# Kernel optimization log

Measured on AMD Instinct MI355X. Metric: run time of the kernel, lower is better.

## Reference

```python
"""Hybrid bidirectional encoder trunk: DEPTH post-norm DeepNorm layers.

Token-mixing sub-layer: one combined input projection whose output columns are
partitioned into three parallel head groups that all read the same input:
  * Hyena order-2 gated long convolution (512 channels, 8 groups x 64): centred
    width-3 short conv on (v, x1, x2), bidirectional implicit filters of length
    SEQ from a Sin-FFN over sinusoidal position features times an exponential
    decay window, applied by FFT with zero padding to 2L;
  * differential attention (4 heads, q/k halves of dim 64, values of dim 128,
    rotary theta=10000 on the full q/k head dim, learned lambda, per-head RMS
    sub-norm, swept over 128-query blocks);
  * memory cross-attention (4 heads of dim 128) into 256 memory tokens.
Group outputs are concatenated (1536) and mapped by one output projection:
  x <- LayerNorm(alpha * x + mix(x)).
Channel sub-layer: gated MLP with a centred width-3 depthwise conv between the
up-projection and the SiLU gate:  x <- LayerNorm(alpha * x + ffn(x)).

Inputs: x (BATCH, SEQ, D_MODEL), mem (BATCH, 256, D_MODEL), per-layer weights
stacked on a leading DEPTH axis.  Output: (BATCH, SEQ, D_MODEL).
"""
import math
import jax
import jax.numpy as jnp
from jax import lax

D_MODEL = 1024
BATCH = 16
SEQ = 2048
DEPTH = 1

MEM_TOKENS = 256
HYENA_WIDTH = 512
HYENA_ORDER = 2
FILTER_EMB = 33
FILTER_HIDDEN = 64
FILTER_OUT_SCALE = 0.1
HYENA_TARGET = 1e-2
HYENA_FAST_DECAY_PCT = 0.3
HYENA_SLOW_DECAY_PCT = 1.5
HYENA_MIN_DECAY = math.log(HYENA_TARGET) / HYENA_FAST_DECAY_PCT
HYENA_MAX_DECAY = math.log(HYENA_TARGET) / HYENA_SLOW_DECAY_PCT
DIFF_HEADS = 4
DIFF_HEAD_DIM = 64
DIFF_WIDTH = DIFF_HEADS * 2 * DIFF_HEAD_DIM
MEM_HEADS = 4
MEM_HEAD_DIM = 128
MEM_WIDTH = MEM_HEADS * MEM_HEAD_DIM
MIX_WIDTH = HYENA_WIDTH + DIFF_WIDTH + MEM_WIDTH
IN_WIDTH = 3 * HYENA_WIDTH + 3 * DIFF_WIDTH + MEM_WIDTH
D_FF = 2816
SHORT_CONV = 3
ROPE_THETA = 10000.0
Q_BLOCK = 128
LN_EPS = 1e-5
RMS_EPS = 1e-5
DEEPNORM_ALPHA = (2.0 * DEPTH) ** 0.25
DEEPNORM_BETA = (8.0 * DEPTH) ** -0.25


def layer_norm(x, g, b):
    xf = x.astype(jnp.float32)
    mu = jnp.mean(xf, axis=-1, keepdims=True)
    xc = xf - mu
    var = jnp.mean(xc * xc, axis=-1, keepdims=True)
    return (xc * lax.rsqrt(var + LN_EPS) * g.astype(jnp.float32) + b.astype(jnp.float32)).astype(x.dtype)


def dwconv3(x, w, b):
    xp = jnp.pad(x, ((0, 0), (1, 1), (0, 0)))
    return xp[:, :-2] * w[0] + xp[:, 1:-1] * w[1] + xp[:, 2:] * w[2] + b


def rope_tables(seq_len, dim):
    inv_freq = ROPE_THETA ** (-jnp.arange(0, dim, 2, dtype=jnp.float32) / dim)
    ang = jnp.arange(seq_len, dtype=jnp.float32)[:, None] * inv_freq[None, :]
    ang = jnp.concatenate([ang, ang], axis=-1)
    return jnp.cos(ang), jnp.sin(ang)


def apply_rope(t, cos, sin):
    half = t.shape[-1] // 2
    tf = t.astype(jnp.float32)
    rot = jnp.concatenate([-tf[..., half:], tf[..., :half]], axis=-1)
    return (tf * cos + rot * sin).astype(t.dtype)


def hyena_filter_spectrum(seq_len, w1, b1, freq, w2, b2, w3):
    '''rfft of the bidirectional implicit filters laid out on 2L points: (L+1, ORDER, C).'''
    f32 = jnp.float32
    t = jnp.linspace(0.0, 1.0, seq_len, dtype=f32)[:, None]
    bands = (FILTER_EMB - 1) // 2
    fr = jnp.linspace(1e-4, bands - 1, bands, dtype=f32)[None, :]
    w = 2.0 * math.pi * jnp.arange(seq_len, dtype=f32)[:, None] / seq_len
    z = jnp.concatenate([t, jnp.cos(fr * w), -jnp.sin(fr * w)], axis=-1)
    freq = freq.astype(f32)
    h = jnp.sin(freq * (z @ w1.astype(f32) + b1.astype(f32)))
    h = jnp.sin(freq * (h @ w2.astype(f32) + b2.astype(f32)))
    h = h @ w3.astype(f32)
    deltas = jnp.abs(jnp.linspace(HYENA_MIN_DECAY, HYENA_MAX_DECAY, HYENA_WIDTH, dtype=f32))
    decay = jnp.exp(-t * deltas[None, :])
    h = h.reshape(seq_len, HYENA_ORDER, 2, HYENA_WIDTH) * decay[:, None, None, :]
    h_fwd, h_bwd = h[:, :, 0], h[:, :, 1]
    k = jnp.concatenate([h_fwd, jnp.zeros_like(h_fwd[:1]), h_bwd[:0:-1]], axis=0)
    return jnp.fft.rfft(k, axis=0)


def fft_long_conv(z, k_f, bias):
    L = z.shape[1]
    z_f = jnp.fft.rfft(z, n=2 * L, axis=1)
    y = jnp.fft.irfft(z_f * k_f[None], n=2 * L, axis=1)[:, :L]
    return y + z * bias


def hyena_mixer(u, conv_w, conv_b, k_f, bias):
    u = dwconv3(u, conv_w, conv_b).astype(jnp.float32)
    v, x1, x2 = jnp.split(u, 3, axis=-1)
    bias = bias.astype(jnp.float32)
    z = x1 * fft_long_conv(v, k_f[:, 0], bias[0])
    z = x2 * fft_long_conv(z, k_f[:, 1], bias[1])
    return z


def diff_attention(q, k, v, lam_params, subln_g, lambda_init):
    B, S = q.shape[0], q.shape[1]
    d = DIFF_HEAD_DIM
    cos, sin = rope_tables(S, d)
    q = apply_rope(jnp.transpose(q, (0, 2, 3, 1, 4)), cos, sin)
    k = apply_rope(jnp.transpose(k, (0, 2, 3, 1, 4)), cos, sin)
    v = jnp.transpose(v, (0, 2, 1, 3))
    lp = lam_params.astype(jnp.float32)
    lam = jnp.exp(jnp.sum(lp[0] * lp[1])) - jnp.exp(jnp.sum(lp[2] * lp[3])) + lambda_init
    scale = d ** -0.5
    n_blk = S // Q_BLOCK
    q_blocks = jnp.moveaxis(q.reshape(B, DIFF_HEADS, 2, n_blk, Q_BLOCK, d), 3, 0)

    def attend(q_blk):
        s = jnp.einsum('bhcqd,bhckd->bhcqk', q_blk, k).astype(jnp.float32) * scale
        p = jax.nn.softmax(s, axis=-1)
        a = p[:, :, 0] - lam * p[:, :, 1]
        return jnp.einsum('bhqk,bhke->bhqe', a.astype(v.dtype), v)

    o = lax.map(attend, q_blocks)
    o = jnp.moveaxis(o, 0, 2).reshape(B, DIFF_HEADS, S, 2 * d)
    of = o.astype(jnp.float32)
    of = of * lax.rsqrt(jnp.mean(of * of, axis=-1, keepdims=True) + RMS_EPS)
    of = of * subln_g.astype(jnp.float32) * (1.0 - lambda_init)
    return jnp.transpose(of, (0, 2, 1, 3)).reshape(B, S, DIFF_WIDTH).astype(v.dtype)


def memory_attention(q, mem, w_kv):
    B, S = q.shape[0], q.shape[1]
    M = mem.shape[1]
    q = q.reshape(B, S, MEM_HEADS, MEM_HEAD_DIM)
    kv = mem @ w_kv
    k, v = jnp.split(kv, 2, axis=-1)
    k = k.reshape(B, M, MEM_HEADS, MEM_HEAD_DIM)
    v = v.reshape(B, M, MEM_HEADS, MEM_HEAD_DIM)
    s = jnp.einsum('bshd,bmhd->bhsm', q, k).astype(jnp.float32) * (MEM_HEAD_DIM ** -0.5)
    p = jax.nn.softmax(s, axis=-1)
    o = jnp.einsum('bhsm,bmhd->bshd', p.astype(v.dtype), v)
    return o.reshape(B, S, MEM_WIDTH)


def setup_inputs(seed: int = 0) -> dict:
    key = jax.random.key(seed)
    ks = jax.random.split(key, 24)
    f32 = jnp.float32

    def nrm(k, shape, scale):
        return jax.random.normal(k, shape, f32) * scale

    L = DEPTH
    return {
        'x': nrm(ks[0], (BATCH, SEQ, D_MODEL), 1.0),
        'mem': nrm(ks[1], (BATCH, MEM_TOKENS, D_MODEL), 1.0),
        'w_in': nrm(ks[2], (L, D_MODEL, IN_WIDTH), D_MODEL ** -0.5),
        'hy_conv_w': nrm(ks[3], (L, SHORT_CONV, 3 * HYENA_WIDTH), SHORT_CONV ** -0.5),
        'hy_conv_b': nrm(ks[4], (L, 3 * HYENA_WIDTH), 0.02),
        'hy_w1': nrm(ks[5], (L, FILTER_EMB, FILTER_HIDDEN), FILTER_EMB ** -0.5),
        'hy_b1': nrm(ks[6], (L, FILTER_HIDDEN), 0.1),
        'hy_freq': 1.0 + nrm(ks[7], (L, FILTER_HIDDEN), 0.1),
        'hy_w2': nrm(ks[8], (L, FILTER_HIDDEN, FILTER_HIDDEN), FILTER_HIDDEN ** -0.5),
        'hy_b2': nrm(ks[9], (L, FILTER_HIDDEN), 0.1),
        'hy_w3': nrm(ks[10], (L, FILTER_HIDDEN, 2 * HYENA_ORDER * HYENA_WIDTH), FILTER_OUT_SCALE * FILTER_HIDDEN ** -0.5),
        'hy_bias': nrm(ks[11], (L, HYENA_ORDER, HYENA_WIDTH), 0.5),
        'diff_lambda': nrm(ks[12], (L, 4, DIFF_HEAD_DIM), 0.1),
        'diff_subln_g': 1.0 + nrm(ks[13], (L, 2 * DIFF_HEAD_DIM), 0.02),
        'mem_w_kv': nrm(ks[14], (L, D_MODEL, 2 * MEM_WIDTH), D_MODEL ** -0.5),
        'w_out': nrm(ks[15], (L, MIX_WIDTH, D_MODEL), DEEPNORM_BETA * MIX_WIDTH ** -0.5),
        'ln1_g': 1.0 + nrm(ks[16], (L, D_MODEL), 0.02),
        'ln1_b': nrm(ks[17], (L, D_MODEL), 0.02),
        'ffn_w_up': nrm(ks[18], (L, D_MODEL, 2 * D_FF), D_MODEL ** -0.5),
        'ffn_conv_w': nrm(ks[19], (L, SHORT_CONV, 2 * D_FF), SHORT_CONV ** -0.5),
        'ffn_conv_b': nrm(ks[20], (L, 2 * D_FF), 0.02),
        'ffn_w_down': nrm(ks[21], (L, D_FF, D_MODEL), DEEPNORM_BETA * D_FF ** -0.5),
        'ln2_g': 1.0 + nrm(ks[22], (L, D_MODEL), 0.02),
        'ln2_b': nrm(ks[23], (L, D_MODEL), 0.02),
    }


def reference(x, mem, w_in, hy_conv_w, hy_conv_b, hy_w1, hy_b1, hy_freq, hy_w2, hy_b2, hy_w3,
              hy_bias, diff_lambda, diff_subln_g, mem_w_kv, w_out, ln1_g, ln1_b,
              ffn_w_up, ffn_conv_w, ffn_conv_b, ffn_w_down, ln2_g, ln2_b):
    B, S = x.shape[0], x.shape[1]
    s1 = 3 * HYENA_WIDTH
    s2 = s1 + DIFF_WIDTH
    s3 = s2 + DIFF_WIDTH
    s4 = s3 + DIFF_WIDTH
    for l in range(DEPTH):
        lambda_init = 0.8 - 0.6 * math.exp(-0.3 * l)
        proj = x @ w_in[l]
        hy_u, dq, dk, dv, mq = jnp.split(proj, [s1, s2, s3, s4], axis=-1)
        k_f = hyena_filter_spectrum(S, hy_w1[l], hy_b1[l], hy_freq[l], hy_w2[l], hy_b2[l], hy_w3[l])
        y_h = hyena_mixer(hy_u, hy_conv_w[l], hy_conv_b[l], k_f, hy_bias[l]).astype(x.dtype)
        y_d = diff_attention(dq.reshape(B, S, DIFF_HEADS, 2, DIFF_HEAD_DIM),
                             dk.reshape(B, S, DIFF_HEADS, 2, DIFF_HEAD_DIM),
                             dv.reshape(B, S, DIFF_HEADS, 2 * DIFF_HEAD_DIM),
                             diff_lambda[l], diff_subln_g[l], lambda_init)
        y_m = memory_attention(mq, mem, mem_w_kv[l])
        mix = jnp.concatenate([y_h, y_d, y_m], axis=-1) @ w_out[l]
        x = layer_norm(DEEPNORM_ALPHA * x + mix, ln1_g[l], ln1_b[l])
        h = dwconv3(x @ ffn_w_up[l], ffn_conv_w[l], ffn_conv_b[l])
        g, u = jnp.split(h, 2, axis=-1)
        y = (jax.nn.silu(g) * u) @ ffn_w_down[l]
        x = layer_norm(DEEPNORM_ALPHA * x + y, ln2_g[l], ln2_b[l])
    return x
```

## Files before the change

### kernel.hip

```cpp
#include <hip/hip_runtime.h>
#include <hip/hip_cooperative_groups.h>
#include <cstdio>
#include <cstdint>
namespace cg = cooperative_groups;
#define LAS __attribute__((address_space(3)))
namespace pg8 {
#define PG8_LAS __attribute__((address_space(3)))
typedef unsigned short bf16_t;
typedef short bf16x8 __attribute__((ext_vector_type(8)));
typedef float f32x4 __attribute__((ext_vector_type(4)));
typedef unsigned u32x4 __attribute__((ext_vector_type(4)));
constexpr int BM = 256, BK = 64, HALF = 128, HTB = HALF * BK * 2  , STAGE_BYTES = 8 * HTB, NXCD = 8, WGM = 8;

__host__ __device__ __forceinline__ int lds_byte(int r, int c) { const int st = (r >> 4) * 2 + (c >> 5), rr = r & 15, cc = c & 31, ob = rr * 64 + cc * 2; return st * 1024 + (ob ^ (((ob >> 9) & 1) << 5)); }
__host__ __device__ __forceinline__ void stage_rc(int b, int& R, int& C) { const int st = b / 1024, sb = b % 1024, swz = sb ^ (((sb >> 9) & 1) << 5); R = (st >> 1) * 16 + swz / 64; C = (st & 1) * 32 + (swz % 64) / 2; }
__host__ __device__ __forceinline__ int perm32(int rho) { const int n = rho >> 4, i = rho & 15; return 8 * (i >> 2) + 4 * n + (i & 3); }

struct Unit { int pm, pn; };
struct Gemm { const bf16_t* A; const bf16_t* Bt; int M, N, K; };

struct StaticOrder {
    int nM, nN, nwg, G, c;
    __host__ __device__ void init(int M, int N, int G_, int c_) { nM = M / BM; nN = N / BM; nwg = nM * nN; G = G_; c = c_; }
    __host__ __device__ bool next(int i, Unit& u) const {
// ... 151 lines not shown
constexpr size_t WS_STAT = 29 * MiB + 524288;
constexpr size_t WS_XB   = 30 * MiB;
constexpr size_t WS_X1B  = 30 * MiB;
constexpr size_t WS_HTD  = 94 * MiB;
constexpr size_t WS_MEMB = 110 * MiB;
constexpr size_t WS_QKM  = 118 * MiB;
constexpr size_t WS_HT   = 214 * MiB;
constexpr size_t WS_KMEM = 342 * MiB;
constexpr size_t WS_VMT  = 346 * MiB;
constexpr size_t WS_KF   = 350 * MiB;
constexpr size_t WS_MIX  = 382 * MiB;
constexpr size_t WS_HH   = 96 * MiB;
constexpr size_t WS_ACT  = 272 * MiB;
constexpr size_t WS_BAR  = 478 * MiB;
constexpr size_t WS_CNT  = 478 * MiB + 16384;
constexpr size_t WS_XG   = 478 * MiB + 65536;
constexpr size_t WS_END  = 478 * MiB + 65536 + 2 * MiB;

__device__ __forceinline__ unsigned pk2(float lo, float hi) { unsigned r; asm volatile("v_cvt_pk_bf16_f32 %0, %1, %2" : "=v"(r) : "v"(lo), "v"(hi)); return r; }
__device__ __forceinline__ float bf2f(bf16_t v) { return __uint_as_float((unsigned)v << 16); }
__device__ __forceinline__ float lo2f(unsigned v) { return __uint_as_float(v << 16); }
__device__ __forceinline__ float hi2f(unsigned v) { return __uint_as_float(v & 0xffff0000u); }
#define LDS_WAIT() asm volatile("s_waitcnt lgkmcnt(0)" ::: "memory")

#ifndef FFT_HOST
#define FFT_FN __device__ __forceinline__
#define FFT_SYNC() __syncthreads()
typedef float cplx __attribute__((ext_vector_type(2)));
typedef LAS cplx* fftbuf_t;
FFT_FN float cos2pi(float r) { return __builtin_amdgcn_cosf(r); }
FFT_FN float sin2pi(float r) { return __builtin_amdgcn_sinf(r); }
#endif
FFT_FN cplx mk2(float x, float y) { cplx r; r.x = x; r.y = y; return r; }
FFT_FN cplx cadd(cplx a, cplx b) { return mk2(a.x + b.x, a.y + b.y); }
FFT_FN cplx csub(cplx a, cplx b) { return mk2(a.x - b.x, a.y - b.y); }
FFT_FN cplx cmul(cplx a, cplx b) { return mk2(a.x * b.x - a.y * b.y, a.x * b.y + a.y * b.x); }
template <bool INV> FFT_FN cplx muli(cplx a) { return INV ? mk2(-a.y, a.x) : mk2(a.y, -a.x); }
FFT_FN int padi(int i) { return i + (i >> 3); }

template <bool INV> FFT_FN void dft8(cplx (&v)[8]) {
    const float R = 0.70710678118654752f;
    const cplx a0 = cadd(v[0], v[4]), a1 = csub(v[0], v[4]), a2 = cadd(v[2], v[6]), a3 = muli<INV>(csub(v[2], v[6]));
    const cplx a4 = cadd(v[1], v[5]), a5 = csub(v[1], v[5]), a6 = cadd(v[3], v[7]), a7 = muli<INV>(csub(v[3], v[7]));
    const cplx b0 = cadd(a0, a2), b2 = csub(a0, a2), b1 = cadd(a1, a3), b3 = csub(a1, a3);
    const cplx b4 = cadd(a4, a6), b6 = muli<INV>(csub(a4, a6));
    const cplx t5 = cadd(a5, a7), t7 = csub(a5, a7);
// ... 93 lines not shown
    __device__ __forceinline__ void operator()(const f32x4 (&acc)[2][2][4][2], const pg8::Unit& u, int wr, int wc, int fr, int fq) const {
        const int row0 = u.pm * 256 + wr * 64 + fr, col0 = u.pn * 256 + wc * 32 + 8 * fq;
        const bool rot = u.pn < 4;
#pragma unroll
        for (int ai = 0; ai < 2; ++ai)
#pragma unroll
            for (int m = 0; m < 4; ++m) { const int row = row0 + ai * 128 + m * 16; bf16_t* rowp = O + (size_t)row * MIXW + col0;
#pragma unroll
                for (int bj = 0; bj < 2; ++bj) { f32x4 v0 = acc[ai][bj][m][0], v1 = acc[ai][bj][m][1];
                    if (rot) { const int pos = row & (SEQ - 1), i0 = ((col0 + bj * 128) & 63) >> 1;
                        const f32x4* rp = (const f32x4*)(rope + pos * 32 + i0); const f32x4 r0 = rp[0], r1 = rp[1];
                        f32x4 o0, o1;
                        o0[0] = v0[0] * r0[0] - v0[1] * r0[1]; o0[1] = v0[1] * r0[0] + v0[0] * r0[1];
                        o0[2] = v0[2] * r0[2] - v0[3] * r0[3]; o0[3] = v0[3] * r0[2] + v0[2] * r0[3];
                        o1[0] = v1[0] * r1[0] - v1[1] * r1[1]; o1[1] = v1[1] * r1[0] + v1[0] * r1[1];
                        o1[2] = v1[2] * r1[2] - v1[3] * r1[3]; o1[3] = v1[3] * r1[2] + v1[2] * r1[3];
                        v0 = o0; v1 = o1; }
                    u32x4 w; w.x = pk2(v0[0], v0[1]); w.y = pk2(v0[2], v0[3]); w.z = pk2(v1[0], v1[1]); w.w = pk2(v1[2], v1[3]);
                    *(u32x4*)(rowp + bj * 128) = w; } }
    }
};
constexpr int XCH_OFF = 131072 + 1024;
__device__ __forceinline__ void stat_put(LAS cplx* ST, int rowl, int wc, int fq, float s1, float s2, bool first) {
    s1 += __shfl_xor(s1, 16); s2 += __shfl_xor(s2, 16); s1 += __shfl_xor(s1, 32); s2 += __shfl_xor(s2, 32);
    if (fq == 0) { LAS cplx* p = ST + rowl * 4 + wc; cplx v; v.x = s1; v.y = s2; if (!first) { const cplx o = *p; v.x += o.x; v.y += o.y; } *p = v; }
}
struct EpiRes {
    static constexpr bool PERM = false, AFTER_DRAIN = false;
    const float* X; float* O; LAS unsigned char* lds; mutable int ecnt;
    __device__ __forceinline__ void operator()(const f32x4 (&acc)[2][2][4][2], const pg8::Unit& u, int wr, int wc, int fr, int fq) const {
        const int row0 = u.pm * 256 + wr * 64 + fr, col0 = u.pn * 256 + wc * 32 + 4 * fq;
        LAS cplx* ST = (LAS cplx*)(lds + XCH_OFF) + (ecnt & 1) * 1024; const bool first = true; ++ecnt;
#pragma unroll
        for (int ai = 0; ai < 2; ++ai) {
            f32x4 xv[4][2][2];
#pragma unroll
            for (int m = 0; m < 4; ++m)
#pragma unroll
                for (int bj = 0; bj < 2; ++bj)
#pragma unroll
                    for (int n = 0; n < 2; ++n) xv[m][bj][n] = *(const f32x4*)(X + (size_t)(row0 + ai * 128 + m * 16) * DM + col0 + bj * 128 + 16 * n);
            asm volatile("" ::: "memory");
#pragma unroll
            for (int m = 0; m < 4; ++m) { float s1 = 0.f, s2 = 0.f;
#pragma unroll
                for (int bj = 0; bj < 2; ++bj)
#pragma unroll
// ... 13 lines not shown
#pragma unroll
        for (int ai = 0; ai < 2; ++ai)
#pragma unroll
            for (int bj = 0; bj < 2; ++bj) {
                f32x4 rv[4][2], gv[2], bv[2]; float2 st[4];
#pragma unroll
                for (int m = 0; m < 4; ++m) { const int row = row0 + ai * 128 + m * 16; st[m] = stat[row];
#pragma unroll
                    for (int n = 0; n < 2; ++n) rv[m][n] = *(const f32x4*)(R + (size_t)row * DM + col0 + bj * 128 + 16 * n); }
#pragma unroll
                for (int n = 0; n < 2; ++n) { gv[n] = *(const f32x4*)(g + col0 + bj * 128 + 16 * n); bv[n] = *(const f32x4*)(b + col0 + bj * 128 + 16 * n); }
                asm volatile("" ::: "memory");
#pragma unroll
                for (int m = 0; m < 4; ++m) { float s1 = 0.f, s2 = 0.f;
#pragma unroll
                    for (int n = 0; n < 2; ++n) { const f32x4 x1 = (rv[m][n] - st[m].x) * st[m].y * gv[n] + bv[n]; const f32x4 o = acc[ai][bj][m][n] + x1 * ALPHA;
                        *(f32x4*)(O + (size_t)(row0 + ai * 128 + m * 16) * DM + col0 + bj * 128 + 16 * n) = o;
                        s1 += (o[0] + o[1]) + (o[2] + o[3]); s2 += (o[0] * o[0] + o[1] * o[1]) + (o[2] * o[2] + o[3] * o[3]); }
                    stat_put(ST, ai * 128 + wr * 64 + m * 16 + fr, wc, fq, s1, s2, first && bj == 0); }
            }
    }
};
template <int MODE> struct EpiLn {
    static constexpr bool PERM = false, AFTER_DRAIN = true;
    const float* RES; float* OF; bf16_t* OB; const float* g; const float* b; unsigned long long* XG; unsigned* CNT;
    __device__ __forceinline__ void operator()(const f32x4 (&)[2][2][4][2], const pg8::Unit&, int, int, int, int) const {}
    __device__ __forceinline__ void fused(f32x4 (&acc)[2][2][4][2], const pg8::Unit& u, int wr, int wc, int fr, int fq, LAS unsigned char* lds, int wid, int lane) const {
        const int tid = wid * 64 + lane, row0 = u.pm * 256 + wr * 64 + fr, col0 = u.pn * 256 + wc * 32 + 4 * fq;
        LAS cplx* ST = (LAS cplx*)(lds + XCH_OFF); LAS cplx* MR = (LAS cplx*)(lds + XCH_OFF + 8192);
#pragma unroll
        for (int ai = 0; ai < 2; ++ai) {
            f32x4 xv[4][2][2];
#pragma unroll
            for (int m = 0; m < 4; ++m)
#pragma unroll
                for (int bj = 0; bj < 2; ++bj)
#pragma unroll
                    for (int n = 0; n < 2; ++n) xv[m][bj][n] = *(const f32x4*)(RES + (size_t)(row0 + ai * 128 + m * 16) * DM + col0 + bj * 128 + 16 * n);
#pragma unroll
            for (int m = 0; m < 4; ++m) { float s1 = 0.f, s2 = 0.f;
#pragma unroll
                for (int bj = 0; bj < 2; ++bj)
#pragma unroll
                    for (int n = 0; n < 2; ++n) { const f32x4 o = acc[ai][bj][m][n] + xv[m][bj][n] * ALPHA; acc[ai][bj][m][n] = o;
                        s1 += (o[0] + o[1]) + (o[2] + o[3]); s2 += (o[0] * o[0] + o[1] * o[1]) + (o[2] * o[2] + o[3] * o[3]); }
                stat_put(ST, ai * 128 + wr * 64 + m * 16 + fr, wc, fq, s1, s2, true); }
        }
        asm volatile("s_waitcnt lgkmcnt(0)" ::: "memory"); __syncthreads();
        float m1 = 0.f, m2 = 0.f;
        if (tid < 256) { const cplx a0 = ST[tid * 4 + 0], a1 = ST[tid * 4 + 1], a2 = ST[tid * 4 + 2], a3 = ST[tid * 4 + 3];
            m1 = (a0.x + a1.x) + (a2.x + a3.x); m2 = (a0.y + a1.y) + (a2.y + a3.y);
            __hip_atomic_store(XG + (size_t)(u.pm * 4 + u.pn) * 256 + tid, ((unsigned long long)__float_as_uint(m2) << 32) | __float_as_uint(m1), __ATOMIC_RELAXED, __HIP_MEMORY_SCOPE_AGENT); }
        asm volatile("s_waitcnt vmcnt(0)" ::: "memory");
        __syncthreads();
        if (tid == 0) {
            (void)__hip_atomic_fetch_add(CNT + u.pm * 16, 1u, __ATOMIC_RELAXED, __HIP_MEMORY_SCOPE_AGENT);
            unsigned sp = 0;
            while (__hip_atomic_load(CNT + u.pm * 16, __ATOMIC_RELAXED, __HIP_MEMORY_SCOPE_AGENT) < 4u) { __builtin_amdgcn_s_sleep(1); if (++sp > (1u << 22)) break; }
            __builtin_amdgcn_fence(__ATOMIC_ACQUIRE, "agent");
            asm volatile("s_waitcnt vmcnt(0)" ::: "memory");
        }
        __syncthreads();
        if (tid < 256) { float t1 = m1, t2 = m2;
#pragma unroll
            for (int jj = 1; jj < 4; ++jj) { const unsigned long long w = __hip_atomic_load(XG + (size_t)(u.pm * 4 + ((u.pn + jj) & 3)) * 256 + tid, __ATOMIC_RELAXED, __HIP_MEMORY_SCOPE_AGENT);
                t1 += __uint_as_float((unsigned)w); t2 += __uint_as_float((unsigned)(w >> 32)); }
            const float mean = t1 * (1.0f / DM), var = fmaxf(t2 * (1.0f / DM) - mean * mean, 0.f);
            cplx mr; mr.x = mean; mr.y = rsqrtf(var + LN_EPS); MR[tid] = mr; }
        __syncthreads();
#pragma unroll
        for (int bj = 0; bj < 2; ++bj)
#pragma unroll
            for (int n = 0; n < 2; ++n) { const int c = col0 + bj * 128 + 16 * n; const f32x4 gv = *(const f32x4*)(g + c), bv = *(const f32x4*)(b + c);
#pragma unroll
                for (int ai = 0; ai < 2; ++ai)
#pragma unroll
                    for (int m = 0; m < 4; ++m) { const int rl = ai * 128 + wr * 64 + m * 16 + fr; const cplx mr = MR[rl];
                        const f32x4 y = (acc[ai][bj][m][n] - mr.x) * mr.y * gv + bv; const size_t off = (size_t)(u.pm * 256 + rl) * DM + c;
                        *(f32x4*)(OF + off) = y;
                        if (MODE == 1) { u32x2 w; w.x = pk2(y[0], y[1]); w.y = pk2(y[2], y[3]); *(u32x2*)(OB + off) = w; } } }
    }
};
struct OneUnitKb : OneUnit {
    __device__ __forceinline__ int lda(int) const { return 64; }
    __device__ __forceinline__ size_t kstep_a() const { return (size_t)NT * 64 * 2; }
};
struct PairOrder : pg8::StaticOrder {
    bool pair;
    __device__ __forceinline__ static int vcu_of(int c) { return (c & 7) * 32 + (c >> 3); }
    __device__ __forceinline__ bool next(int i, pg8::Unit& u) const {
        if (!pair) return pg8::StaticOrder::next(i, u);
        if (i > 1) return false;
        const int v = vcu_of(c); u.pm = 2 * (v >> 2) + i; u.pn = v & 3; return true; }
};
struct KbOrder : pg8::StaticOrder {
    __device__ __forceinline__ int lda(int) const { return 64; }
    __device__ __forceinline__ size_t kstep_a() const { return (size_t)NT * 64 * 2; }
};
struct PairKb : PairOrder {
    __device__ __forceinline__ int lda(int) const { return 64; }
    __device__ __forceinline__ size_t kstep_a() const { return (size_t)NT * 64 * 2; }
};
struct RevOrder : pg8::StaticOrder {
    __device__ __forceinline__ bool next(int i, pg8::Unit& u) const { const int rounds = (nwg + G - 1) / G; if (i >= rounds) return false; return pg8::StaticOrder::next(rounds - 1 - i, u); }
};
// ... 230 lines not shown
        fft_invL(X, TW, tid, v);
        { const float w0 = cw[1024 + c], w1 = cw[1536 + 1024 + c], w2 = cw[3072 + 1024 + c], b = cb[1024 + c], hb1 = hb[512 + c];
#pragma unroll
          for (int k = 0; k < 4; ++k) { const int n = tid + 512 * k; const float xa = conv3s(STG + 4 * HY_SEG, n, w0, w1, w2, b), xb = conv3s(STG + 5 * HY_SEG, n, w0, w1, w2, b);
              const float oa = xa * (v[k].x + hb1 * va[k]), ob = xb * (v[k].y + hb1 * vb[k]);
              const unsigned pw = pk2(oa, ob);
#pragma unroll
              for (int hh = 0; hh < 2; ++hh) { u32x4& o = oacc[2 * k + hh]; const unsigned nw = hh ? (pw & 0xffff0000u) : (pw << 16);
                  o.x = __builtin_amdgcn_alignbit(o.y, o.x, 16); o.y = __builtin_amdgcn_alignbit(o.z, o.y, 16); o.z = __builtin_amdgcn_alignbit(o.w, o.z, 16); o.w = (o.w >> 16) | nw; } } }
        __syncthreads();
        if (cc < 7) {
#pragma unroll
            for (int i = 0; i < 3; ++i) { const int id = tid + 512 * i, sg = id >> 8, ch = id & 255; *(LAS u32x4*)(STG + sg * HY_SEG + 8 + ch * 8) = nx[i]; } }
        __syncthreads();
    }
    int tw_ = tid0; asm volatile("" : "+v"(tw_)); const int tid = tw_;
#pragma unroll
    for (int k = 0; k < 4; ++k)
#pragma unroll
        for (int hh = 0; hh < 2; ++hh) *(u32x4*)(MIX + (size_t)((ba + hh) * SEQ + tid + 512 * k) * MIXW + cgp * 8) = oacc[2 * k + hh];
}

constexpr int ATT_KP = 272, ATT_VP = 144, ATT_KB = 64 * ATT_KP, ATT_VB = 128 * ATT_VP, ATT_VOFF = 2 * ATT_KB;
__device__ __forceinline__ void att_vput(LAS unsigned char* p, u32x4 q) { u32x2 lo, hi; lo.x = q.x; lo.y = q.y; hi.x = q.z; hi.y = q.w; *(LAS u32x2*)p = lo; *(LAS u32x2*)(p + 16) = hi; }
template <int NC> __device__ __forceinline__ void attn_unit(LAS unsigned char* lds, const bf16_t* Qp, int ldq, const bf16_t* Kp, int ldk, const bf16_t* Vt, int ldv, int nkeys, float sl2,
                                                            bf16_t* Op, int ldo, float lam, const float* subg, int tid) {
    constexpr int NSTEP = (NC == 2) ? 4 : 8;
    const int lane = tid & 63, wave = tid >> 6, r = lane & 31, h = lane >> 5;
    const int qb = (NC == 2) ? (wave & 3) : wave, comp = (NC == 2) ? (wave >> 2) : 0, dbase = comp * 64;
    bf16x8 qf[NSTEP];
#pragma unroll
    for (int st = 0; st < NSTEP; ++st) qf[st] = *(const bf16x8*)(Qp + (size_t)(qb * 32 + r) * ldq + dbase + 16 * st + 8 * h);
    f32x16 o[4];
#pragma unroll
    for (int et = 0; et < 4; ++et)
#pragma unroll
        for (int i = 0; i < 16; ++i) o[et][i] = 0.f;
    float mold = -INFINITY, lsum = 0.f;
    const int kr0 = tid >> 4, kc = tid & 15, vr0 = tid >> 3, vc = tid & 7;
    const bf16_t* kg = Kp + (size_t)kr0 * ldk + kc * 8; const bf16_t* vg = Vt + (size_t)vr0 * ldv + vc * 8;
    const int kl = kr0 * ATT_KP + kc * 16, vl = ATT_VOFF + vr0 * ATT_VP + (vc >> 1) * 32 + (vc & 1) * 8;
    const int nt = nkeys / 64;
    u32x4 pk0, pk1, pv0, pv1;
    pk0 = *(const u32x4*)(kg); pk1 = *(const u32x4*)(kg + (size_t)32 * ldk); pv0 = *(const u32x4*)(vg); pv1 = *(const u32x4*)(vg + (size_t)64 * ldv);
    *(LAS u32x4*)(lds + kl) = pk0; *(LAS u32x4*)(lds + kl + 32 * ATT_KP) = pk1; att_vput(lds + vl, pv0); att_vput(lds + vl + 64 * ATT_VP, pv1);
    __syncthreads();
    for (int it = 0; it < nt; ++it) {
        const int cur = it & 1; const bool more = (it + 1 < nt);
        if (more) { const bf16_t* kg2 = kg + (size_t)(it + 1) * 64 * ldk; const bf16_t* vg2 = vg + (it + 1) * 64;
            pk0 = *(const u32x4*)(kg2); pk1 = *(const u32x4*)(kg2 + (size_t)32 * ldk); pv0 = *(const u32x4*)(vg2); pv1 = *(const u32x4*)(vg2 + (size_t)64 * ldv); }
        LAS unsigned char* Kb = lds + cur * ATT_KB; LAS unsigned char* Vb = lds + ATT_VOFF + cur * ATT_VB;
        f32x16 s[2];
#pragma unroll
        for (int kb = 0; kb < 2; ++kb) {
#pragma unroll
            for (int i = 0; i < 16; ++i) s[kb][i] = 0.f;
#pragma unroll
            for (int st = 0; st < NSTEP; ++st) { const bf16x8 a = *(const LAS bf16x8*)(Kb + (kb * 32 + r) * ATT_KP + (dbase + 16 * st + 8 * h) * 2);
                s[kb] = __builtin_amdgcn_mfma_f32_32x32x16_bf16(a, qf[st], s[kb], 0, 0, 0); } }
        float mx = s[0][0];
#pragma unroll
        for (int i = 1; i < 16; ++i) mx = fmaxf(mx, s[0][i]);
#pragma unroll
        for (int i = 0; i < 16; ++i) mx = fmaxf(mx, s[1][i]);
        mx = fmaxf(mx, __shfl_xor(mx, 32));
        const float mnew = fmaxf(mold, mx * sl2), alpha = __builtin_amdgcn_exp2f(mold - mnew); mold = mnew;
        float ps = 0.f;
#pragma unroll
        for (int kb = 0; kb < 2; ++kb)
#pragma unroll
            for (int i = 0; i < 16; ++i) { const float p = __builtin_amdgcn_exp2f(__builtin_fmaf(s[kb][i], sl2, -mnew)); s[kb][i] = p; ps += p; }
        lsum = lsum * alpha + ps;
#pragma unroll
        for (int et = 0; et < 4; ++et)
#pragma unroll
            for (int i = 0; i < 16; ++i) o[et][i] *= alpha;
#pragma unroll
        for (int kb = 0; kb < 2; ++kb)
#pragma unroll
            for (int s2 = 0; s2 < 2; ++s2) {
                u32x4 pw; pw.x = pk2(s[kb][8 * s2 + 0], s[kb][8 * s2 + 1]); pw.y = pk2(s[kb][8 * s2 + 2], s[kb][8 * s2 + 3]); pw.z = pk2(s[kb][8 * s2 + 4], s[kb][8 * s2 + 5]); pw.w = pk2(s[kb][8 * s2 + 6], s[kb][8 * s2 + 7]);
                const bf16x8 pf = __builtin_bit_cast(bf16x8, pw);
#pragma unroll
                for (int et = 0; et < 4; ++et) { const u32x4 aw = *(const LAS u32x4*)(Vb + (et * 32 + r) * ATT_VP + (kb * 2 + s2) * 32 + h * 16);
                    o[et] = __builtin_amdgcn_mfma_f32_32x32x16_bf16(__builtin_bit_cast(bf16x8, aw), pf, o[et], 0, 0, 0); } }
        if (more) { const int nb = cur ^ 1;
            *(LAS u32x4*)(lds + nb * ATT_KB + kl) = pk0; *(LAS u32x4*)(lds + nb * ATT_KB + kl + 32 * ATT_KP) = pk1;
            att_vput(lds + nb * ATT_VB + vl, pv0); att_vput(lds + nb * ATT_VB + vl + 64 * ATT_VP, pv1); }
        __syncthreads();
    }
    lsum += __shfl_xor(lsum, 32);
    const float inv = 1.0f / lsum;
    if (NC == 1) {
        bf16_t* orow = Op + (size_t)(qb * 32 + r) * ldo;
#pragma unroll
        for (int et = 0; et < 4; ++et)
#pragma unroll
            for (int g = 0; g < 4; ++g) { u32x2 w; w.x = pk2(o[et][4 * g] * inv, o[et][4 * g + 1] * inv); w.y = pk2(o[et][4 * g + 2] * inv, o[et][4 * g + 3] * inv);
                *(u32x2*)(orow + et * 32 + 8 * g + 4 * h) = w; }
    } else {
        LAS float* XL = (LAS float*)lds;
        if (comp == 1) {
#pragma unroll
            for (int et = 0; et < 4; ++et)
#pragma unroll
                for (int i = 0; i < 16; ++i) XL[(qb * 64 + et * 16 + i) * 64 + lane] = o[et][i] * inv;
        }
        __syncthreads();
        if (comp == 0) {
            float ss = 0.f;
#pragma unroll
            for (int et = 0; et < 4; ++et)
#pragma unroll
                for (int i = 0; i < 16; ++i) { const float ov = o[et][i] * inv - lam * XL[(qb * 64 + et * 16 + i) * 64 + lane]; o[et][i] = ov; ss += ov * ov; }
            ss += __shfl_xor(ss, 32);
            const float rs = rsqrtf(ss * (1.0f / 128.0f) + RMS_EPS) * 0.8f;
            bf16_t* orow = Op + (size_t)(qb * 32 + r) * ldo;
#pragma unroll
            for (int et = 0; et < 4; ++et)
#pragma unroll
                for (int g = 0; g < 4; ++g) { const int e = et * 32 + 8 * g + 4 * h; const f32x4 gv = *(const f32x4*)(subg + e);
                    u32x2 w; w.x = pk2(o[et][4 * g] * rs * gv[0], o[et][4 * g + 1] * rs * gv[1]); w.y = pk2(o[et][4 * g + 2] * rs * gv[2], o[et][4 * g + 3] * rs * gv[3]);
                    *(u32x2*)(orow + e) = w; }
        }
        __syncthreads();
    }
}

template <bool TO_BF16> __device__ __forceinline__ void ln_rows(float* io, bf16_t* ob, float2* stat, const float* g, const float* b, int tid, float* alt = nullptr) {
    const int lane = tid & 63, gw = blockIdx.x * NWAVE + (tid >> 6), ngw = gridDim.x * NWAVE;
    f32x4 gv[4], bv[4];
#pragma unroll
    for (int j = 0; j < 4; ++j) { gv[j] = ((const f32x4*)g)[lane + 64 * j]; bv[j] = ((const f32x4*)b)[lane + 64 * j]; }
    for (int row0 = gw; row0 < NT; row0 += 2 * ngw) {
        f32x4 v[2][4];
#pragma unroll
        for (int u = 0; u < 2; ++u) { const int row = row0 + u * ngw; if (row < NT) { const f32x4* xr = (const f32x4*)(io + (size_t)row * DM) + lane;
#pragma unroll
            for (int j = 0; j < 4; ++j) v[u][j] = xr[64 * j]; } }
#pragma unroll
        for (int u = 0; u < 2; ++u) { const int row = row0 + u * ngw; if (row >= NT) continue;
            float s = 0.f;
#pragma unroll
            for (int j = 0; j < 4; ++j) s += (v[u][j][0] + v[u][j][1]) + (v[u][j][2] + v[u][j][3]);
#pragma unroll
            for (int o = 1; o < 64; o <<= 1) s += __shfl_xor(s, o);
            const float mean = s * (1.0f / DM); float s2 = 0.f;
#pragma unroll
            for (int j = 0; j < 4; ++j) { v[u][j] = v[u][j] - mean; s2 += (v[u][j][0] * v[u][j][0] + v[u][j][1] * v[u][j][1]) + (v[u][j][2] * v[u][j][2] + v[u][j][3] * v[u][j][3]); }
#pragma unroll
            for (int o = 1; o < 64; o <<= 1) s2 += __shfl_xor(s2, o);
            const float rstd = rsqrtf(s2 * (1.0f / DM) + LN_EPS);
            if (TO_BF16) {
                u32x2* o8 = (u32x2*)(ob + (size_t)row * DM) + lane;
#pragma unroll
                for (int j = 0; j < 4; ++j) { const f32x4 y = v[u][j] * rstd * gv[j] + bv[j]; u32x2 w; w.x = pk2(y[0], y[1]); w.y = pk2(y[2], y[3]); o8[64 * j] = w; }
                if (lane == 0) { float2 st; st.x = mean; st.y = rstd; stat[row] = st; }
            } else {
                f32x4* wr_ = (alt ? (f32x4*)(alt + (size_t)row * DM) : (f32x4*)(io + (size_t)row * DM)) + lane;
#pragma unroll
                for (int j = 0; j < 4; ++j) wr_[64 * j] = v[u][j] * rstd * gv[j] + bv[j];
            }
        }
    }
}

__device__ __forceinline__ void convgate_half(const bf16_t* HH, bf16_t* ACT, const float* cw, const float* cb, int half, int tid) {
    constexpr int NG = DFF / 8; const int total = (NT / 2) * NG;
    for (int idx = blockIdx.x * NTHR + tid; idx < total; idx += gridDim.x * NTHR) {
        const int rl = idx / NG, cg8 = idx - rl * NG, n0 = cg8 * 8, t = rl & (SEQ - 1);
        const bf16_t* hp = HH + (size_t)rl * (2 * DFF);
        float gsum[8], usum[8];
#pragma unroll
        for (int e = 0; e < 8; ++e) { gsum[e] = cb[n0 + e]; usum[e] = cb[DFF + n0 + e]; }
// ... 180 lines not shown
    if (a.ws == nullptr) grid.sync();
    xcd_barrier(bar);

    for (int rep = 0; rep < REP_G1; ++rep) {
    if (PH(1)) { NEWPHASE(); pg8::Gemm g{XB, WALL, NT, 1536, DM}; pg8::StaticOrder S; S.init(g.M, g.N, G, cu);
      EpiRope E{QKM, (const float2*)(ws + WS_ROPE)};
      pg8::gemm_phase<EpiRope, pg8::StaticOrder, true, true>(lds, g, S, E); }
    if (PH(2)) { NEWPHASE(); pg8::Gemm g{WALL + (size_t)1536 * DM, XB, 2048, NT, DM}; pg8::StaticOrder S; S.init(g.M, g.N, G, cu);
      EpiB E{HT, NT};
      pg8::gemm_phase<EpiB, pg8::StaticOrder, true, true>(lds, g, S, E); }
    }
    if (PH(3)) { NEWPHASE(); const bool isK = cu < 32, on = cu < 64; const int c2 = cu - 32;
      pg8::Gemm g; EpiB E; OneUnit S;
      if (isK) { g = pg8::Gemm{MEMB, WKV, NMT, 512, DM}; E = EpiB{KMEM, 512}; S = OneUnit{cu >> 1, cu & 1, on}; }
      else { g = pg8::Gemm{WKV + (size_t)512 * DM, MEMB, 512, NMT, DM}; E = EpiB{VMT, NMT}; S = OneUnit{(c2 >> 4) & 1, c2 & 15, on}; }
      pg8::gemm_phase<EpiB, OneUnit, false, true>(lds, g, S, E);
      __syncthreads();
      if (!on) for (int it = cu - 64; it < 1024; it += G - 64) filter_fft_item((const float*)(ws + WS_HTD), KF, lds, it, tid); }
    xcd_barrier(bar);

    { NEWPHASE(); const int xcd = cu & 7, j = cu >> 3;
      float lam;
      { const float* lp = a.in[12]; const int l6 = tid & 63; float s01 = lp[l6] * lp[64 + l6], s23 = lp[128 + l6] * lp[192 + l6];
#pragma unroll
        for (int o = 1; o < 64; o <<= 1) { s01 += __shfl_xor(s01, o); s23 += __shfl_xor(s23, o); }
        lam = expf(s01) - expf(s23) + 0.2f; }
      if (PH(4)) for (int i = 0; i < 4 * REP_DIFF; ++i) {
          const int bh = ((i & 3) * 8 + xcd) * 2 + (j >> 4), qblk = j & 15, b = bh >> 2, hd = bh & 3;
          const size_t tok0 = (size_t)b * SEQ;
          attn_unit<2>(lds, QKM + (tok0 + qblk * 128) * MIXW + hd * 128, MIXW, QKM + tok0 * MIXW + 512 + hd * 128, MIXW,
                       HT + (size_t)(1536 + hd * 128) * NT + tok0, NT, SEQ, 0.125f * 1.4426950408889634f,
                       MIX + (tok0 + qblk * 128) * MIXW + 512 + hd * 128, MIXW, lam, a.in[13], tid); }
      if (PH(5)) for (int i = 0; i < 2 * REP_MEM; ++i) {
          const int bh = ((i & 1) * 8 + xcd) * 4 + (j >> 3), qblk = j & 7, b = bh >> 2, hd = bh & 3;
          const size_t tok0 = (size_t)b * SEQ;
          attn_unit<1>(lds, QKM + (tok0 + qblk * 256) * MIXW + 1024 + hd * 128, MIXW, KMEM + (size_t)b * MEMT * 512 + hd * 128, 512,
                       VMT + (size_t)(hd * 128) * NMT + b * MEMT, NMT, MEMT, 0.08838834764831845f * 1.4426950408889634f,
                       MIX + (tok0 + qblk * 256) * MIXW + 1024 + hd * 128, MIXW, 0.f, nullptr, tid); }
      if (PH(6)) for (int i = 0; i < 2 * REP_HY; ++i) {
          const int cgp = ((i & 1) * 8 + xcd) * 4 + (j >> 3), bp = j & 7;
          hyena_item(HT, KF, a.in[3], a.in[4], a.in[11], MIX, lds, bp, cgp, tid); } }
    xcd_barrier(bar);

#ifdef REP_SYNC
    for (int rep = 0; rep < REP_SYNC; ++rep) xcd_barrier(bar);
#endif
    const bool pair = (G == 256);
    if (pair) {
        if (PH(7)) for (int pass = 0; pass < 2; ++pass) { NEWPHASE(); const int v = PairOrder::vcu_of(cu);
            pg8::Gemm g{MIX, (const bf16_t*)(ws + WS_WOUT), NT, DM, MIXW}; OneUnit S{2 * (v >> 2) + pass, v & 3, true};
            EpiLn<1> E{a.in[0], a.out, X1B, a.in[16], a.in[17], (unsigned long long*)(ws + WS_XG), (unsigned*)(ws + WS_CNT)};
            pg8::gemm_phase<EpiLn<1>, OneUnit, false, true>(lds, g, S, E); }
        xcd_barrier(bar);
    } else {
        { NEWPHASE(); pg8::Gemm g{MIX, (const bf16_t*)(ws + WS_WOUT), NT, DM, MIXW}; pg8::StaticOrder S; S.init(g.M, g.N, G, cu);
          EpiRes E{a.in[0], a.out, lds, 0};
          pg8::gemm_phase<EpiRes, pg8::StaticOrder, true, true>(lds, g, S, E); }
        xcd_barrier(bar);
        { NEWPHASE(); ln_rows<true>(a.out, X1B, STAT, a.in[16], a.in[17], tid); }
        xcd_barrier(bar);
    }
    for (int rep = 0; rep < REP_G4; ++rep) if (PH(9)) { NEWPHASE(); pg8::Gemm g{X1B, (const bf16_t*)(ws + WS_WUP), FFN_MT * 256, 2 * DFF, DM}; FfnOrder S; S.init(g.M, g.N, G, cu); S.cw = a.in[19]; S.cb = a.in[20]; S.lds = lds; S.cnt = 0;
      EpiFfn E{ACT, lds, 0};
      pg8::gemm_phase<EpiFfn, FfnOrder, true, true>(lds, g, S, E); }
    xcd_barrier(bar);
    if (pair) {
        if (PH(11)) for (int pass = 0; pass < 2; ++pass) { NEWPHASE(); const int v = PairOrder::vcu_of(cu);
            pg8::Gemm g{ACT, (const bf16_t*)(ws + WS_WDN), NT, DM, DFF}; OneUnitKb S; S.pm = 2 * (v >> 2) + pass; S.pn = v & 3; S.on = true;
            EpiLn<2> E{a.out, a.out, nullptr, a.in[22], a.in[23], (unsigned long long*)(ws + WS_XG) + 128 * 4 * 256, (unsigned*)(ws + WS_CNT) + 128 * 16};
            pg8::gemm_phase<EpiLn<2>, OneUnitKb, false, true>(lds, g, S, E); }
    } else {
        { NEWPHASE(); pg8::Gemm g{ACT, (const bf16_t*)(ws + WS_WDN), NT, DM, DFF}; KbOrder S; S.init(g.M, g.N, G, cu);
          EpiRes2 E{a.out, a.out, STAT, a.in[16], a.in[17], lds, 0};
          pg8::gemm_phase<EpiRes2, KbOrder, true, true>(lds, g, S, E); }
        xcd_barrier(bar);
        { NEWPHASE(); ln_rows<false>(a.out, nullptr, nullptr, a.in[22], a.in[23], tid); }
    }
}

extern "C" void kernel_launch(void* const* d_in, const int* in_sizes, int n_in, void* d_out, int out_size, void* d_ws, size_t ws_size, hipStream_t stream) {
    static int grid = 0;
    if (grid == 0) {
        if (n_in != 24 || out_size != NT * DM || ws_size < WS_END) { fprintf(stderr, "kernel_launch: unexpected shapes (n_in %d, out %d, ws %zu)\n", n_in, out_size, ws_size); grid = -1; return; }
        int dev = 0, cus = 0, per_cu = 0;
        hipGetDevice(&dev); hipDeviceGetAttribute(&cus, hipDeviceAttributeMultiprocessorCount, dev);
        if (hipFuncSetAttribute((const void*)hybrid_fwd, hipFuncAttributeMaxDynamicSharedMemorySize, LDS_BYTES) != hipSuccess) { fprintf(stderr, "kernel_launch: hipFuncSetAttribute failed\n"); grid = -1; return; }
        if (hipOccupancyMaxActiveBlocksPerMultiprocessor(&per_cu, (const void*)hybrid_fwd, NTHR, LDS_BYTES) != hipSuccess || per_cu < 1) { fprintf(stderr, "kernel_launch: occupancy query says %d\n", per_cu); per_cu = 1; }
        (void)hipGetLastError();
        grid = cus * per_cu;
        fprintf(stderr, "kernel_launch: grid %d (cus %d x %d)\n", grid, cus, per_cu);
    }
    if (grid < 0) return;
    if (hipMemsetAsync((char*)d_ws + WS_BAR, 0, 32768, stream) != hipSuccess) { fprintf(stderr, "kernel_launch: memset failed\n"); return; }
// ... 8 lines not shown
```

Measured before the change: 1.631 ms.

## Pipeline the two LayerNorm-epilogue GEMM passes and use permlane swaps for reductions

The output-projection and FFN-down GEMMs in the paired-CU path now run their two M-tiles as one pipelined gemm_phase through a new QuadTwo order. The fused LayerNorm epilogue is invoked from the main epilogue callback instead of after the drain, so loads for the second tile can overlap the first tile's epilogue. Cross-lane reductions in stat_put, the attention softmax and the LayerNorm rows switch from shfl_xor to permlane16/32 swaps and ds_bpermute, and the residual loads are reordered to cut register pressure. This risks LDS conflicts between the epilogue exchange buffers and in-flight pipeline stages.

After: 1.622 ms. About the same (-0.6%).

```diff
diff --git a/kernel.hip b/kernel.hip
--- a/kernel.hip
+++ b/kernel.hip
@@ -197,6 +197,13 @@
 __device__ __forceinline__ float lo2f(unsigned v) { return __uint_as_float(v << 16); }
 __device__ __forceinline__ float hi2f(unsigned v) { return __uint_as_float(v & 0xffff0000u); }
 #define LDS_WAIT() asm volatile("s_waitcnt lgkmcnt(0)" ::: "memory")
+__device__ __forceinline__ float xsum16(float v) { const auto r_ = __builtin_amdgcn_permlane16_swap(__float_as_uint(v), __float_as_uint(v), false, false); return __uint_as_float(r_[0]) + __uint_as_float(r_[1]); }
+__device__ __forceinline__ float xsum32(float v) { const auto r_ = __builtin_amdgcn_permlane32_swap(__float_as_uint(v), __float_as_uint(v), false, false); return __uint_as_float(r_[0]) + __uint_as_float(r_[1]); }
+__device__ __forceinline__ float wave_allsum(float v, int lane) {
+#pragma unroll
+    for (int o = 1; o < 16; o <<= 1) v += __int_as_float(__builtin_amdgcn_ds_bpermute((lane ^ o) << 2, __float_as_int(v)));
+    return xsum32(xsum16(v));
+}
 
 #ifndef FFT_HOST
 #define FFT_FN __device__ __forceinline__
@@ -336,7 +343,7 @@
 };
 constexpr int XCH_OFF = 131072 + 1024;
 __device__ __forceinline__ void stat_put(LAS cplx* ST, int rowl, int wc, int fq, float s1, float s2, bool first) {
-    s1 += __shfl_xor(s1, 16); s2 += __shfl_xor(s2, 16); s1 += __shfl_xor(s1, 32); s2 += __shfl_xor(s2, 32);
+    s1 = xsum32(xsum16(s1)); s2 = xsum32(xsum16(s2));
     if (fq == 0) { LAS cplx* p = ST + rowl * 4 + wc; cplx v; v.x = s1; v.y = s2; if (!first) { const cplx o = *p; v.x += o.x; v.y += o.y; } *p = v; }
 }
 struct EpiRes {
@@ -396,29 +403,32 @@
     }
 };
 template <int MODE> struct EpiLn {
-    static constexpr bool PERM = false, AFTER_DRAIN = true;
-    const float* RES; float* OF; bf16_t* OB; const float* g; const float* b; unsigned long long* XG; unsigned* CNT;
-    __device__ __forceinline__ void operator()(const f32x4 (&)[2][2][4][2], const pg8::Unit&, int, int, int, int) const {}
+    static constexpr bool PERM = false, AFTER_DRAIN = false;
+    const float* RES; float* OF; bf16_t* OB; const float* g; const float* b; unsigned long long* XG; unsigned* CNT; LAS unsigned char* ldsp;
+    __device__ __forceinline__ void operator()(const f32x4 (&acc)[2][2][4][2], const pg8::Unit& u, int wr, int wc, int fr, int fq) const {
+        const int t_ = threadIdx.x; fused(const_cast<f32x4 (&)[2][2][4][2]>(acc), u, wr, wc, fr, fq, ldsp, __builtin_amdgcn_readfirstlane(t_ >> 6), t_ & 63); }
     __device__ __forceinline__ void fused(f32x4 (&acc)[2][2][4][2], const pg8::Unit& u, int wr, int wc, int fr, int fq, LAS unsigned char* lds, int wid, int lane) const {
         const int tid = wid * 64 + lane, row0 = u.pm * 256 + wr * 64 + fr, col0 = u.pn * 256 + wc * 32 + 4 * fq;
         LAS cplx* ST = (LAS cplx*)(lds + XCH_OFF); LAS cplx* MR = (LAS cplx*)(lds + XCH_OFF + 8192);
 #pragma unroll
         for (int ai = 0; ai < 2; ++ai) {
-            f32x4 xv[4][2][2];
-#pragma unroll
-            for (int m = 0; m < 4; ++m)
-#pragma unroll
-                for (int bj = 0; bj < 2; ++bj)
-#pragma unroll
-                    for (int n = 0; n < 2; ++n) xv[m][bj][n] = *(const f32x4*)(RES + (size_t)(row0 + ai * 128 + m * 16) * DM + col0 + bj * 128 + 16 * n);
-#pragma unroll
-            for (int m = 0; m < 4; ++m) { float s1 = 0.f, s2 = 0.f;
-#pragma unroll
-                for (int bj = 0; bj < 2; ++bj)
-#pragma unroll
-                    for (int n = 0; n < 2; ++n) { const f32x4 o = acc[ai][bj][m][n] + xv[m][bj][n] * ALPHA; acc[ai][bj][m][n] = o;
-                        s1 += (o[0] + o[1]) + (o[2] + o[3]); s2 += (o[0] * o[0] + o[1] * o[1]) + (o[2] * o[2] + o[3] * o[3]); }
-                stat_put(ST, ai * 128 + wr * 64 + m * 16 + fr, wc, fq, s1, s2, true); }
+            float s1[4], s2[4];
+#pragma unroll
+            for (int m = 0; m < 4; ++m) { s1[m] = 0.f; s2[m] = 0.f; }
+#pragma unroll
+            for (int bj = 0; bj < 2; ++bj)
+#pragma unroll
+                for (int n = 0; n < 2; ++n) {
+                    f32x4 xv[4];
+#pragma unroll
+                    for (int m = 0; m < 4; ++m) xv[m] = *(const f32x4*)(RES + (size_t)(row0 + ai * 128 + m * 16) * DM + col0 + bj * 128 + 16 * n);
+                    asm volatile("" ::: "memory");
+#pragma unroll
+                    for (int m = 0; m < 4; ++m) { const f32x4 o = acc[ai][bj][m][n] + xv[m] * ALPHA; acc[ai][bj][m][n] = o;
+                        s1[m] += (o[0] + o[1]) + (o[2] + o[3]); s2[m] += (o[0] * o[0] + o[1] * o[1]) + (o[2] * o[2] + o[3] * o[3]); }
+                }
+#pragma unroll
+            for (int m = 0; m < 4; ++m) stat_put(ST, ai * 128 + wr * 64 + m * 16 + fr, wc, fq, s1[m], s2[m], true);
         }
         asm volatile("s_waitcnt lgkmcnt(0)" ::: "memory"); __syncthreads();
         float m1 = 0.f, m2 = 0.f;
@@ -455,6 +465,16 @@
                         if (MODE == 1) { u32x2 w; w.x = pk2(y[0], y[1]); w.y = pk2(y[2], y[3]); *(u32x2*)(OB + off) = w; } } }
     }
 };
+struct QuadTwo { int q, j;
+    __device__ __forceinline__ bool next(int i, pg8::Unit& u) const { if (i > 1) return false; u.pm = 2 * q + i; u.pn = j; return true; }
+    __device__ __forceinline__ void a_ready(const pg8::Unit&) const {}
+    __device__ __forceinline__ void done(const pg8::Unit&) const {}
+    __device__ __forceinline__ long a_off(const pg8::Unit& u, size_t tstep) const { return (long)((size_t)u.pm * tstep); }
+    __device__ __forceinline__ int lda(int K) const { return K; }
+    __device__ __forceinline__ size_t kstep_a() const { return 128; } };
+struct QuadTwoKb : QuadTwo {
+    __device__ __forceinline__ int lda(int) const { return 64; }
+    __device__ __forceinline__ size_t kstep_a() const { return (size_t)NT * 64 * 2; } };
 struct OneUnitKb : OneUnit {
     __device__ __forceinline__ int lda(int) const { return 64; }
     __device__ __forceinline__ size_t kstep_a() const { return (size_t)NT * 64 * 2; }
@@ -731,6 +751,8 @@
 }
 
 constexpr int ATT_KP = 272, ATT_VP = 144, ATT_KB = 64 * ATT_KP, ATT_VB = 128 * ATT_VP, ATT_VOFF = 2 * ATT_KB;
+__device__ __forceinline__ float half_swap_max(float v) { const auto r_ = __builtin_amdgcn_permlane32_swap(__float_as_uint(v), __float_as_uint(v), false, false); return fmaxf(__uint_as_float(r_[0]), __uint_as_float(r_[1])); }
+__device__ __forceinline__ float half_swap_sum(float v) { const auto r_ = __builtin_amdgcn_permlane32_swap(__float_as_uint(v), __float_as_uint(v), false, false); return __uint_as_float(r_[0]) + __uint_as_float(r_[1]); }
 __device__ __forceinline__ void att_vput(LAS unsigned char* p, u32x4 q) { u32x2 lo, hi; lo.x = q.x; lo.y = q.y; hi.x = q.z; hi.y = q.w; *(LAS u32x2*)p = lo; *(LAS u32x2*)(p + 16) = hi; }
 template <int NC> __device__ __forceinline__ void attn_unit(LAS unsigned char* lds, const bf16_t* Qp, int ldq, const bf16_t* Kp, int ldk, const bf16_t* Vt, int ldv, int nkeys, float sl2,
                                                             bf16_t* Op, int ldo, float lam, const float* subg, int tid) {
@@ -772,7 +794,7 @@
         for (int i = 1; i < 16; ++i) mx = fmaxf(mx, s[0][i]);
 #pragma unroll
         for (int i = 0; i < 16; ++i) mx = fmaxf(mx, s[1][i]);
-        mx = fmaxf(mx, __shfl_xor(mx, 32));
+        mx = half_swap_max(mx);
         const float mnew = fmaxf(mold, mx * sl2), alpha = __builtin_amdgcn_exp2f(mold - mnew); mold = mnew;
         float ps = 0.f;
 #pragma unroll
@@ -798,7 +820,7 @@
             att_vput(lds + nb * ATT_VB + vl, pv0); att_vput(lds + nb * ATT_VB + vl + 64 * ATT_VP, pv1); }
         __syncthreads();
     }
-    lsum += __shfl_xor(lsum, 32);
+    lsum = half_swap_sum(lsum);
     const float inv = 1.0f / lsum;
     if (NC == 1) {
         bf16_t* orow = Op + (size_t)(qb * 32 + r) * ldo;
@@ -822,7 +844,7 @@
             for (int et = 0; et < 4; ++et)
 #pragma unroll
                 for (int i = 0; i < 16; ++i) { const float ov = o[et][i] * inv - lam * XL[(qb * 64 + et * 16 + i) * 64 + lane]; o[et][i] = ov; ss += ov * ov; }
-            ss += __shfl_xor(ss, 32);
+            ss = half_swap_sum(ss);
             const float rs = rsqrtf(ss * (1.0f / 128.0f) + RMS_EPS) * 0.8f;
             bf16_t* orow = Op + (size_t)(qb * 32 + r) * ldo;
 #pragma unroll
@@ -852,13 +874,11 @@
             float s = 0.f;
 #pragma unroll
             for (int j = 0; j < 4; ++j) s += (v[u][j][0] + v[u][j][1]) + (v[u][j][2] + v[u][j][3]);
-#pragma unroll
-            for (int o = 1; o < 64; o <<= 1) s += __shfl_xor(s, o);
+            s = wave_allsum(s, lane);
             const float mean = s * (1.0f / DM); float s2 = 0.f;
 #pragma unroll
             for (int j = 0; j < 4; ++j) { v[u][j] = v[u][j] - mean; s2 += (v[u][j][0] * v[u][j][0] + v[u][j][1] * v[u][j][1]) + (v[u][j][2] * v[u][j][2] + v[u][j][3] * v[u][j][3]); }
-#pragma unroll
-            for (int o = 1; o < 64; o <<= 1) s2 += __shfl_xor(s2, o);
+            s2 = wave_allsum(s2, lane);
             const float rstd = rsqrtf(s2 * (1.0f / DM) + LN_EPS);
             if (TO_BF16) {
                 u32x2* o8 = (u32x2*)(ob + (size_t)row * DM) + lane;
@@ -1085,8 +1105,7 @@
     { NEWPHASE(); const int xcd = cu & 7, j = cu >> 3;
       float lam;
       { const float* lp = a.in[12]; const int l6 = tid & 63; float s01 = lp[l6] * lp[64 + l6], s23 = lp[128 + l6] * lp[192 + l6];
-#pragma unroll
-        for (int o = 1; o < 64; o <<= 1) { s01 += __shfl_xor(s01, o); s23 += __shfl_xor(s23, o); }
+        s01 = wave_allsum(s01, l6); s23 = wave_allsum(s23, l6);
         lam = expf(s01) - expf(s23) + 0.2f; }
       if (PH(4)) for (int i = 0; i < 4 * REP_DIFF; ++i) {
           const int bh = ((i & 3) * 8 + xcd) * 2 + (j >> 4), qblk = j & 15, b = bh >> 2, hd = bh & 3;
@@ -1110,10 +1129,10 @@
 #endif
     const bool pair = (G == 256);
     if (pair) {
-        if (PH(7)) for (int pass = 0; pass < 2; ++pass) { NEWPHASE(); const int v = PairOrder::vcu_of(cu);
-            pg8::Gemm g{MIX, (const bf16_t*)(ws + WS_WOUT), NT, DM, MIXW}; OneUnit S{2 * (v >> 2) + pass, v & 3, true};
-            EpiLn<1> E{a.in[0], a.out, X1B, a.in[16], a.in[17], (unsigned long long*)(ws + WS_XG), (unsigned*)(ws + WS_CNT)};
-            pg8::gemm_phase<EpiLn<1>, OneUnit, false, true>(lds, g, S, E); }
+        if (PH(7)) { NEWPHASE(); const int v = PairOrder::vcu_of(cu);
+            pg8::Gemm g{MIX, (const bf16_t*)(ws + WS_WOUT), NT, DM, MIXW}; QuadTwo S{v >> 2, v & 3};
+            EpiLn<1> E{a.in[0], a.out, X1B, a.in[16], a.in[17], (unsigned long long*)(ws + WS_XG), (unsigned*)(ws + WS_CNT), lds};
+            pg8::gemm_phase<EpiLn<1>, QuadTwo, true, true>(lds, g, S, E); }
         xcd_barrier(bar);
     } else {
         { NEWPHASE(); pg8::Gemm g{MIX, (const bf16_t*)(ws + WS_WOUT), NT, DM, MIXW}; pg8::StaticOrder S; S.init(g.M, g.N, G, cu);
@@ -1128,10 +1147,10 @@
       pg8::gemm_phase<EpiFfn, FfnOrder, true, true>(lds, g, S, E); }
     xcd_barrier(bar);
     if (pair) {
-        if (PH(11)) for (int pass = 0; pass < 2; ++pass) { NEWPHASE(); const int v = PairOrder::vcu_of(cu);
-            pg8::Gemm g{ACT, (const bf16_t*)(ws + WS_WDN), NT, DM, DFF}; OneUnitKb S; S.pm = 2 * (v >> 2) + pass; S.pn = v & 3; S.on = true;
-            EpiLn<2> E{a.out, a.out, nullptr, a.in[22], a.in[23], (unsigned long long*)(ws + WS_XG) + 128 * 4 * 256, (unsigned*)(ws + WS_CNT) + 128 * 16};
-            pg8::gemm_phase<EpiLn<2>, OneUnitKb, false, true>(lds, g, S, E); }
+        if (PH(11)) { NEWPHASE(); const int v = PairOrder::vcu_of(cu);
+            pg8::Gemm g{ACT, (const bf16_t*)(ws + WS_WDN), NT, DM, DFF}; QuadTwoKb S; S.q = v >> 2; S.j = v & 3;
+            EpiLn<2> E{a.out, a.out, nullptr, a.in[22], a.in[23], (unsigned long long*)(ws + WS_XG) + 128 * 4 * 256, (unsigned*)(ws + WS_CNT) + 128 * 16, lds};
+            pg8::gemm_phase<EpiLn<2>, QuadTwoKb, true, true>(lds, g, S, E); }
     } else {
         { NEWPHASE(); pg8::Gemm g{ACT, (const bf16_t*)(ws + WS_WDN), NT, DM, DFF}; KbOrder S; S.init(g.M, g.N, G, cu);
           EpiRes2 E{a.out, a.out, STAT, a.in[16], a.in[17], lds, 0};
```
